# Kernel optimization log

Hardware: AMD Instinct MI355X
Metric: run time of the kernel (lower is better)

Reference implementation:

```python
"""Hybrid bidirectional encoder trunk: 4 interleaved post-norm (DeepNorm) layers.

Layer i uses token mixer (i mod 3): 0 = Fourier (FNet) channel-group mixing,
1 = grouped-query attention with QK RMS-norm and 2-D axial rotary (128-query blocks),
2 = dilated sliding-window attention with three (window, dilation) head groups
combined by softmax denominators. Every layer also cross-attends (4 heads) into
256 memory tokens. One combined input projection per layer yields the mixer's
q/k/v columns, a SiLU gate over [mixer output | memory output] and the memory
queries; one output projection maps the gated concatenation back to D_MODEL.
Residual: h <- LayerNorm(alpha * h + sublayer(h)), alpha = (2*DEPTH)^(1/4).

Inputs:  x (BATCH, SEQ, D_MODEL), mem (BATCH, 256, D_MODEL), parameters.
Output:  (BATCH, SEQ, D_MODEL).
"""
import jax, jax.numpy as jnp
from jax import lax

D_MODEL = 1024
BATCH = 1
SEQ = 16384
DEPTH = 4

N_MIXERS = 3
N_MEM = 256
GRID_W = 64
HEAD_DIM = 64
ROPE_THETA = 10000.0
LN_EPS = 1e-5
RMS_EPS = 1e-6
MASK_VALUE = -1e30

FNET_GROUPS = 4
GQA_Q_HEADS = D_MODEL // HEAD_DIM
GQA_KV_HEADS = GQA_Q_HEADS // 4
Q_BLOCK = 128
DIL_PAIRS = ((128, 1), (512, 4), (2048, 16))
DIL_GROUPS = len(DIL_PAIRS)
DIL_HEADS = D_MODEL // HEAD_DIM
DIL_WIDTH = DIL_GROUPS * DIL_HEADS * HEAD_DIM
MEM_HEADS = 4
MEM_WIDTH = MEM_HEADS * HEAD_DIM
BRANCH_WIDTH = D_MODEL
INNER = BRANCH_WIDTH + MEM_WIDTH
TAIL = INNER + MEM_WIDTH
COLS_A = TAIL
COLS_B = GQA_Q_HEADS * HEAD_DIM + 2 * GQA_KV_HEADS * HEAD_DIM + TAIL
COLS_C = 3 * DIL_WIDTH + TAIL
N_LAYERS_A = (DEPTH + 2) // 3
N_LAYERS_B = (DEPTH + 1) // 3
N_LAYERS_C = DEPTH // 3
DEEPNORM_ALPHA = (2.0 * DEPTH) ** 0.25
DEEPNORM_BETA = (8.0 * DEPTH) ** -0.25


def layer_norm(x, g, b):
    xf = x.astype(jnp.float32)
    mu = jnp.mean(xf, axis=-1, keepdims=True)
    var = jnp.mean(jnp.square(xf - mu), axis=-1, keepdims=True)
    y = (xf - mu) * lax.rsqrt(var + LN_EPS) * g.astype(jnp.float32) + b.astype(jnp.float32)
    return y.astype(x.dtype)


def rms_norm(x, g):
    xf = x.astype(jnp.float32)
    return xf * lax.rsqrt(jnp.mean(jnp.square(xf), axis=-1, keepdims=True) + RMS_EPS) * g.astype(jnp.float32)


def rope_angles(pos, dim):
    inv_freq = ROPE_THETA ** (-(jnp.arange(0, dim, 2, dtype=jnp.float32) / dim))
    return pos.astype(jnp.float32)[:, None] * inv_freq[None, :]


def apply_rope(x, ang):
    x1, x2 = jnp.split(x, 2, axis=-1)
    c = jnp.cos(ang)[:, None, :]
    s = jnp.sin(ang)[:, None, :]
    return jnp.concatenate([x1 * c - x2 * s, x2 * c + x1 * s], axis=-1)


def apply_axial_rope(x, ang_row, ang_col):
    half = x.shape[-1] // 2
    return jnp.concatenate([apply_rope(x[..., :half], ang_row), apply_rope(x[..., half:], ang_col)], axis=-1)


def fourier_mix(h):
    B, S, D = h.shape
    hg = h.astype(jnp.float32).reshape(B, S, FNET_GROUPS, D // FNET_GROUPS)
    y = jnp.fft.fftn(hg, axes=(1, 3), norm="ortho").real
    return y.astype(jnp.float32).reshape(B, S, D)


def gqa_block_attention(q, k, v):
    B, S, Hq, Dh = q.shape
    Hkv = k.shape[2]
    G = Hq // Hkv
    nb = S // Q_BLOCK
    qb = q.reshape(B, nb, Q_BLOCK, Hkv, G, Dh).transpose(1, 0, 3, 4, 2, 5)
    kt = k.transpose(0, 2, 1, 3)
    vt = v.transpose(0, 2, 1, 3)
    scale = Dh ** -0.5

    def one_block(qblk):
        s = jnp.einsum("bhgqd,bhkd->bhgqk", qblk, kt) * scale
        p = jax.nn.softmax(s, axis=-1)
        return jnp.einsum("bhgqk,bhkd->bhgqd", p, vt)

    o = lax.map(one_block, qb)
    return o.transpose(1, 0, 4, 2, 3, 5).reshape(B, S, Hq * Dh)


def dilated_group_attention(q, k, v, dil, side):
    B, S, H, Dh = q.shape
    L = S // dil
    nb = -(-L // side)
    Lp = nb * side

    def to_classes(t):
        t = t.reshape(B, L, dil, H, Dh).transpose(0, 2, 1, 3, 4)
        return jnp.pad(t, ((0, 0), (0, 0), (0, Lp - L), (0, 0), (0, 0)))

    qc, kc, vc = to_classes(q), to_classes(k), to_classes(v)
    qb = qc.reshape(B, dil, nb, side, H, Dh)

    def band(t):
        tp = jnp.pad(t, ((0, 0), (0, 0), (side, side), (0, 0), (0, 0)))
        return jnp.concatenate(
            [tp[:, :, i * side: i * side + Lp].reshape(B, dil, nb, side, H, Dh) for i in range(3)], axis=3)

    kb, vb = band(kc), band(vc)
    qi = jnp.arange(side)
    kj = jnp.arange(3 * side) - side
    in_window = jnp.abs(kj[None, :] - qi[:, None]) <= side
    kabs = jnp.arange(nb)[:, None] * side + kj[None, :]
    valid = (kabs >= 0) & (kabs < L)
    mask = in_window[None, :, :] & valid[:, None, :]

    s = jnp.einsum("bcnqhd,bcnkhd->bcnhqk", qb, kb) * (Dh ** -0.5)
    s = jnp.where(mask[None, None, :, None, :, :], s, MASK_VALUE)
    lse = jax.nn.logsumexp(s, axis=-1)
    p = jnp.exp(s - lse[..., None])
    o = jnp.einsum("bcnhqk,bcnkhd->bcnqhd", p, vb)
    o = o.reshape(B, dil, Lp, H, Dh)[:, :, :L].transpose(0, 2, 1, 3, 4).reshape(B, S, H, Dh)
    lse = lse.transpose(0, 1, 2, 4, 3).reshape(B, dil, Lp, H)[:, :, :L]
    lse = lse.transpose(0, 2, 1, 3).reshape(B, S, H)
    return o, lse


def memory_attention(qm, mk, mv):
    s = jnp.einsum("bshd,bmhd->bhsm", qm, mk) * (qm.shape[-1] ** -0.5)
    p = jax.nn.softmax(s, axis=-1)
    o = jnp.einsum("bhsm,bmhd->bshd", p, mv)
    return o.reshape(qm.shape[0], qm.shape[1], -1)


def setup_inputs(seed: int = 0) -> dict:
    key = jax.random.key(seed)
    ks = jax.random.split(key, 16)
    f32 = jnp.float32
    w_in_scale = D_MODEL ** -0.5
    return {
        "x": jax.random.normal(ks[0], (BATCH, SEQ, D_MODEL), f32),
        "mem": jax.random.normal(ks[1], (BATCH, N_MEM, D_MODEL), f32),
        "ln_in_g": 1.0 + 0.02 * jax.random.normal(ks[2], (D_MODEL,), f32),
        "ln_in_b": 0.02 * jax.random.normal(ks[3], (D_MODEL,), f32),
        "w_mem_kv": jax.random.normal(ks[4], (D_MODEL, 2 * MEM_WIDTH), f32) * w_in_scale,
        "w_in_a": jax.random.normal(ks[5], (N_LAYERS_A, D_MODEL, COLS_A), f32) * w_in_scale,
        "w_in_b": jax.random.normal(ks[6], (N_LAYERS_B, D_MODEL, COLS_B), f32) * w_in_scale,
        "q_norm_g": 1.0 + 0.02 * jax.random.normal(ks[7], (N_LAYERS_B, HEAD_DIM), f32),
        "k_norm_g": 1.0 + 0.02 * jax.random.normal(ks[8], (N_LAYERS_B, HEAD_DIM), f32),
        "w_in_c": jax.random.normal(ks[9], (N_LAYERS_C, D_MODEL, COLS_C), f32) * w_in_scale,
        "w_out": jax.random.normal(ks[10], (DEPTH, INNER, D_MODEL), f32) * (INNER ** -0.5) * DEEPNORM_BETA,
        "ln_g": 1.0 + 0.02 * jax.random.normal(ks[11], (DEPTH, D_MODEL), f32),
        "ln_b": 0.02 * jax.random.normal(ks[12], (DEPTH, D_MODEL), f32),
    }


def reference(x, mem, ln_in_g, ln_in_b, w_mem_kv, w_in_a, w_in_b, q_norm_g, k_norm_g, w_in_c, w_out, ln_g, ln_b):
    B, S, D = x.shape
    ROWS = S // GRID_W
    t = jnp.arange(S)
    row = jnp.repeat(jnp.arange(ROWS), GRID_W, total_repeat_length=S)
    col = jnp.tile(jnp.arange(GRID_W), ROWS)
    ang_1d = rope_angles(t, HEAD_DIM)
    ang_row = rope_angles(row, HEAD_DIM // 2)
    ang_col = rope_angles(col, HEAD_DIM // 2)

    mkv = jnp.matmul(mem, w_mem_kv).astype(jnp.float32).reshape(B, N_MEM, 2, MEM_HEADS, HEAD_DIM)
    mk, mv = mkv[:, :, 0], mkv[:, :, 1]

    h = layer_norm(x, ln_in_g, ln_in_b)
    qw = GQA_Q_HEADS * HEAD_DIM
    kvw = GQA_KV_HEADS * HEAD_DIM
    for i in range(DEPTH):
        kind = i % N_MIXERS
        j = i // N_MIXERS
        if kind == 0:
            proj = jnp.matmul(h, w_in_a[j]).astype(jnp.float32)
            branch = fourier_mix(h)
        elif kind == 1:
            proj = jnp.matmul(h, w_in_b[j]).astype(jnp.float32)
            q = proj[..., :qw].reshape(B, S, GQA_Q_HEADS, HEAD_DIM)
            k = proj[..., qw:qw + kvw].reshape(B, S, GQA_KV_HEADS, HEAD_DIM)
            v = proj[..., qw + kvw:qw + 2 * kvw].reshape(B, S, GQA_KV_HEADS, HEAD_DIM)
            q = apply_axial_rope(rms_norm(q, q_norm_g[j]), ang_row, ang_col)
            k = apply_axial_rope(rms_norm(k, k_norm_g[j]), ang_row, ang_col)
            branch = gqa_block_attention(q, k, v)
        else:
            proj = jnp.matmul(h, w_in_c[j]).astype(jnp.float32)
            qkv = proj[..., :3 * DIL_WIDTH].reshape(B, S, 3, DIL_GROUPS, DIL_HEADS, HEAD_DIM)
            outs = []
            lses = []
            for g, (window, dil) in enumerate(DIL_PAIRS):
                qg = apply_rope(qkv[:, :, 0, g], ang_1d)
                kg = apply_rope(qkv[:, :, 1, g], ang_1d)
                og, lg = dilated_group_attention(qg, kg, qkv[:, :, 2, g], dil, window // (2 * dil))
                outs.append(og)
                lses.append(lg)
            wts = jax.nn.softmax(jnp.stack(lses, axis=0), axis=0)
            branch = jnp.sum(wts[..., None] * jnp.stack(outs, axis=0), axis=0).reshape(B, S, BRANCH_WIDTH)
        tail = proj[..., proj.shape[-1] - TAIL:]
        gate = tail[..., :INNER]
        qm = tail[..., INNER:].reshape(B, S, MEM_HEADS, HEAD_DIM)
        mem_out = memory_attention(qm, mk, mv)
        y = jnp.concatenate([branch, mem_out], axis=-1) * jax.nn.silu(gate)
        y = jnp.matmul(y.astype(h.dtype), w_out[i])
        h = layer_norm(DEEPNORM_ALPHA * h + y.astype(h.dtype), ln_g[i], ln_b[i])
    return h
```

## Files before the change

### kernel.hip

```cpp
#include <hip/hip_runtime.h>
#include <hip/hip_cooperative_groups.h>
#include <cstdio>
#include <cstdint>
namespace cg = cooperative_groups;

#define DEV __device__ __forceinline__
typedef unsigned short bf16_t;
typedef short bf16x8 __attribute__((ext_vector_type(8)));
typedef float f32x4 __attribute__((ext_vector_type(4)));
typedef unsigned u32x4 __attribute__((ext_vector_type(4)));
typedef unsigned u32x2 __attribute__((ext_vector_type(2)));

constexpr int S_ = 16384, DM = 1024;
constexpr float ALPHA = 1.681792830507429f;
constexpr float C2 = 0.125f * 1.4426950408889634f;
constexpr float LN_EPS = 1e-5f;
constexpr size_t MiB = 1u << 20;
constexpr size_t WS_WA = 2 * MiB, WS_WB = 8 * MiB, WS_WC = 14 * MiB, WS_WO = 35 * MiB, WS_WDFT = 45 * MiB, WS_MKV = 45 * MiB + 512 * 1024;
constexpr size_t WS_XN = 48 * MiB, WS_AR = 80 * MiB;
constexpr int NTHREADS = 512;
constexpr int NSTEPS = 32;
constexpr int LDS_BYTES = 147456;


// ... 45 lines not shown
        float sc = 1.f; if (split_cols) { const int t = colt / split_cols; base += (size_t)t * split_stride; colt -= t * split_cols; if (t == 0) sc = scale0; }
        const int col0 = colt + wc * 32 + 8 * fq, bcol0 = u.pn * BM + wc * 32 + 8 * fq;
        f32x4 bv[2][2];
#pragma unroll
        for (int bj = 0; bj < 2; ++bj)
#pragma unroll
            for (int n = 0; n < 2; ++n) bv[bj][n] = bias ? *(const f32x4*)(bias + bcol0 + bj * HALF + 4 * n) : (f32x4){0.f, 0.f, 0.f, 0.f};
#pragma unroll
        for (int ai = 0; ai < 2; ++ai)
#pragma unroll
            for (int m = 0; m < 4; ++m) { bf16_t* rowp = base + (size_t)(row0 + ai * HALF + m * 16) * ldc + col0;
#pragma unroll
                for (int bj = 0; bj < 2; ++bj) { f32x4 v0 = acc[ai][bj][m][0] + bv[bj][0], v1 = acc[ai][bj][m][1] + bv[bj][1];
                    if (ACT == 1) { f32x2 a = gelu_pk((f32x2){v0[0], v0[1]}), b = gelu_pk((f32x2){v0[2], v0[3]}), c = gelu_pk((f32x2){v1[0], v1[1]}), d = gelu_pk((f32x2){v1[2], v1[3]});
                        v0 = (f32x4){a.x, a.y, b.x, b.y}; v1 = (f32x4){c.x, c.y, d.x, d.y}; }
                    v0 = v0 * sc; v1 = v1 * sc; u32x4 w; w.x = cvt_pk_bf16(v0[0], v0[1]); w.y = cvt_pk_bf16(v0[2], v0[3]); w.z = cvt_pk_bf16(v1[0], v1[1]); w.w = cvt_pk_bf16(v1[2], v1[3]);
                    *(u32x4*)(rowp + bj * HALF) = w; } }
    }
};

struct EpiF32 {
    static constexpr bool PERM = false, AFTER_DRAIN = false;
    float* O; int ldc;
    __device__ __forceinline__ void operator()(const f32x4 (&acc)[2][2][4][2], const Unit& u, int wr, int wc, int fr, int fq) const {
        const int row0 = u.pm * BM + wr * 64 + fr, col0 = u.pn * BM + wc * 32 + 4 * fq;
#pragma unroll
        for (int ai = 0; ai < 2; ++ai)
#pragma unroll
            for (int m = 0; m < 4; ++m) { float* rowp = O + (size_t)(row0 + ai * HALF + m * 16) * ldc + col0;
#pragma unroll
                for (int bj = 0; bj < 2; ++bj)
#pragma unroll
                    for (int n = 0; n < 2; ++n) *(f32x4*)(rowp + bj * HALF + n * 16) = acc[ai][bj][m][n]; }
    }
};
template <class Epi, class Sched, bool ALIGN_EPI = false, bool SP2 = false>
__device__ __forceinline__ void gemm_phase(PG8_LAS unsigned char* lds, const Gemm g, const Sched& S, const Epi& E) {
    int tid_ = threadIdx.x; asm volatile("" : "+v"(tid_)); const int tid = tid_, wid = __builtin_amdgcn_readfirstlane(tid >> 6), lane = tid & 63, wr = wid >> 2, wc = wid & 3, fr = lane & 15, fq = lane >> 4;
    const int K = g.K, nt = K / BK;
    unsigned voffA[2], voffB[2];
#pragma unroll
    for (int i = 0; i < 2; ++i) { int R, C; stage_rc(tid * 16 + i * 8192, R, C); const int Rb = Epi::PERM ? ((R & ~31) + perm32(R & 31)) : R;
        voffA[i] = (unsigned)(R * g.lda + C) * 2u; voffB[i] = (unsigned)(Rb * K + C) * 2u; }
    const size_t kstep = (size_t)(BK * 2);
    const size_t hstepB = (size_t)HALF * K * 2, hstepA = (size_t)HALF * g.lda * 2;
    const size_t tstepA = 2 * hstepA, tstepB = 2 * hstepB;
    const unsigned ldsw = (unsigned)wid * 1024u;
    const int aoff = lds_byte(wr * 64 + fr, fq * 8), boff = lds_byte(wc * 32 + fr, fq * 8);
#define PG8_SA(b, h) (((b) * 2 + (h)) * HTB)
#define PG8_SB(b, h) ((4 + (b) * 2 + (h)) * HTB)
#define PG8_STAGE(bufoff, gbase, voff) do { _Pragma("unroll") for (int _i = 0; _i < 2; ++_i) \
        __builtin_amdgcn_global_load_lds((const unsigned*)((const char*)(gbase) + (voff)[_i]), (PG8_LAS unsigned*)(lds + (bufoff) + ldsw + _i * 8192), 16, 0, 0); } while (0)
#define PG8_LDA(dst, b, h) do { _Pragma("unroll") for (int m = 0; m < 4; ++m) _Pragma("unroll") for (int k = 0; k < 2; ++k) dst[m][k] = *(const PG8_LAS bf16x8*)(lds + PG8_SA(b, h) + aoff + m * 2048 + k * 1024); } while (0)
#define PG8_LDB(dst, b, h) do { _Pragma("unroll") for (int n = 0; n < 2; ++n) _Pragma("unroll") for (int k = 0; k < 2; ++k) dst[n][k] = *(const PG8_LAS bf16x8*)(lds + PG8_SB(b, h) + boff + n * 2048 + k * 1024); } while (0)
#define PG8_MMA(ai, bj, At, Bt) do { __builtin_amdgcn_s_setprio(1); _Pragma("unroll") for (int m = 0; m < 4; ++m) _Pragma("unroll") for (int n = 0; n < 2; ++n) _Pragma("unroll") for (int k = 0; k < 2; ++k) \
        acc[ai][bj][m][n] = __builtin_amdgcn_mfma_f32_16x16x32_bf16(Bt[n][k], At[m][k], acc[ai][bj][m][n], 0, 0, 0); __builtin_amdgcn_s_setprio(0); } while (0)
#define PG8_WAIT_V(n) asm volatile("s_waitcnt vmcnt(" #n ")" ::: "memory")
#define PG8_WAIT_L(n) asm volatile("s_waitcnt lgkmcnt(" #n ")" ::: "memory")
#define PG8_BAR __builtin_amdgcn_s_barrier()
#define PG8_SCHED __builtin_amdgcn_sched_barrier(0)
    Unit cur, nxt; int ui = 0;
    if (!S.next(0, cur)) return;
    f32x4 acc[2][2][4][2];
#pragma unroll
    for (int a = 0; a < 2; ++a)
#pragma unroll
// ... 329 lines not shown
    float* out; unsigned char* ws;
    int s0, s1;
};

DEV float bf2f(bf16_t b) { return __uint_as_float(((unsigned)b) << 16); }
DEV bf16_t f2bf(float f) { unsigned u = __float_as_uint(f); return (bf16_t)((u + 0x7fffu + ((u >> 16) & 1u)) >> 16); }
DEV unsigned pk2(float lo, float hi) { return (unsigned)f2bf(lo) | ((unsigned)f2bf(hi) << 16); }
DEV float wave_sum(float v) {
#pragma unroll
    for (int o = 1; o < 64; o <<= 1) v += __shfl_xor(v, o);
    return v;
}
DEV float silu(float x) { return x / (1.f + __expf(-x)); }
DEV void load8(const bf16_t* p, float* o) {
    u32x4 v = *(const u32x4*)p;
    o[0] = __uint_as_float(v.x << 16); o[1] = __uint_as_float(v.x & 0xffff0000u);
    o[2] = __uint_as_float(v.y << 16); o[3] = __uint_as_float(v.y & 0xffff0000u);
    o[4] = __uint_as_float(v.z << 16); o[5] = __uint_as_float(v.z & 0xffff0000u);
    o[6] = __uint_as_float(v.w << 16); o[7] = __uint_as_float(v.w & 0xffff0000u);
}
DEV void store8(bf16_t* p, const float* o) {
    u32x4 v; v.x = pk2(o[0], o[1]); v.y = pk2(o[2], o[3]); v.z = pk2(o[4], o[5]); v.w = pk2(o[6], o[7]);
    *(u32x4*)p = v;
}
DEV int ltid() { int t = threadIdx.x; asm volatile("" : "+v"(t)); return t; }
#define GTID ((size_t)blockIdx.x * blockDim.x + ltid())
#define GSZ ((size_t)gridDim.x * blockDim.x)

DEV void tconv(const float* src, int K, int Ntot, int ncols, bf16_t* dst, int mode) {
    const size_t total = (size_t)ncols * (K / 8);
    for (size_t idx = GTID; idx < total; idx += GSZ) {
        const int n = (int)(idx % ncols), kc = (int)(idx / ncols);
        int sc = n;
        if (mode == 1 && n < 9216) { const int g = n / 3072, rem = n % 3072, which = rem / 1024, r = rem % 1024; sc = which * 3072 + g * 1024 + r; }
        float v[8];
#pragma unroll
        for (int j = 0; j < 8; ++j) v[j] = src[(size_t)(kc * 8 + j) * Ntot + sc];
        store8(dst + (size_t)n * K + kc * 8, v);
    }
}
DEV void make_wdft(bf16_t* w) {
    for (size_t idx = GTID; idx < 512 * 256; idx += GSZ) {
        const int n = (int)(idx >> 8), c = (int)(idx & 255), which = n >> 8, l = n & 255;
        float s, co; sincospif((float)((l * c) & 255) / 128.f, &s, &co);
        w[idx] = f2bf(which == 0 ? co : -s);
    }
}
DEV void make_mkv(const float* mem, const float* w, bf16_t* MKb, bf16_t* MVp) {
    for (size_t idx = GTID; idx < 256 * 512; idx += GSZ) {
        const int m = (int)(idx >> 9), n = (int)(idx & 511);
        float a = 0.f;
        for (int k = 0; k < 1024; ++k) a += mem[m * 1024 + k] * w[(size_t)k * 512 + n];
        if (n < 256) MKb[m * 256 + n] = f2bf(a);
        else { const int np = n - 256, kt = m >> 5, s = (m >> 4) & 1, wv = m & 15, hi = (wv >> 2) & 1, e = (wv & 3) + 4 * (wv >> 3);
               MVp[((np * 8 + kt) * 2 + s) * 16 + hi * 8 + e] = f2bf(a); }
    }
}
DEV void make_rope1d(float* tab) {
    for (size_t idx = GTID; idx < (size_t)S_ * 32; idx += GSZ) {
        const int t = (int)(idx >> 5), i = (int)(idx & 31);
        const float inv = powf(10000.f, -((float)(2 * i) / 64.f));
        const float a = (float)t * inv;
        tab[idx * 2] = cosf(a); tab[idx * 2 + 1] = sinf(a);
    }
}
DEV void ln_rows(const float* a, const float* y, float alpha, const float* g, const float* b, float* outH, bf16_t* outXN) {
    const int lane = ltid() & 63, wpb = blockDim.x >> 6;
    const int gw = blockIdx.x * wpb + (ltid() >> 6), nw = gridDim.x * wpb;
    for (int row = gw; row < S_; row += nw) {
        f32x4 v[4]; float s = 0.f;
#pragma unroll
        for (int j = 0; j < 4; ++j) {
            v[j] = *(const f32x4*)(a + (size_t)row * DM + j * 256 + lane * 4);
            if (y) { const f32x4 u = *(const f32x4*)(y + (size_t)row * DM + j * 256 + lane * 4); v[j] = v[j] * alpha + u; }
            s += (v[j].x + v[j].y) + (v[j].z + v[j].w);
        }
        const float mean = wave_sum(s) * (1.f / DM); float s2 = 0.f;
#pragma unroll
        for (int j = 0; j < 4; ++j) { v[j] = v[j] - mean; s2 += (v[j].x * v[j].x + v[j].y * v[j].y) + (v[j].z * v[j].z + v[j].w * v[j].w); }
        const float rstd = 1.f / sqrtf(wave_sum(s2) * (1.f / DM) + LN_EPS);
#pragma unroll
        for (int j = 0; j < 4; ++j) {
            const f32x4 gg = *(const f32x4*)(g + j * 256 + lane * 4), bb = *(const f32x4*)(b + j * 256 + lane * 4);
            const f32x4 o = v[j] * rstd * gg + bb;
            *(f32x4*)(outH + (size_t)row * DM + j * 256 + lane * 4) = o;
            u32x2 w; w.x = pk2(o.x, o.y); w.y = pk2(o.z, o.w);
            *(u32x2*)(outXN + (size_t)row * DM + j * 256 + lane * 4) = w;
        }
    }
}
DEV void gemm_simple(const bf16_t* A, int lda, const bf16_t* Bt, int ldb, int M, int N, int K, void* C, int ldc, int f32out) {
    const int lane = ltid() & 63, wpb = blockDim.x >> 6;
    const int gw = blockIdx.x * wpb + (ltid() >> 6), nw = gridDim.x * wpb;
    const int tn = N / 64, tiles = (M / 64) * tn, fr = lane & 15, fq = lane >> 4;
    for (int t = gw; t < tiles; t += nw) {
        const int tm = t / tn, tc = t % tn;
// ... 127 lines not shown
    const int gw = blockIdx.x * wpb + (tid >> 6), nw = gridDim.x * wpb;
    for (int task = gw; task < 128 * 32; task += nw) {
        const int k1 = task >> 5, jt = task & 31, j = jt * 32 + r32, cj = zc(j);
        const bf16_t* tp = T + (size_t)(k1 * 128) * 2048 + cj;
        bf16x8 tr[8], ti[8];
#pragma unroll
        for (int s = 0; s < 8; ++s)
#pragma unroll
            for (int e = 0; e < 8; ++e) { const size_t off = (size_t)(16 * s + 8 * hi + e) * 2048; tr[s][e] = (short)tp[off]; ti[s][e] = (short)tp[off + 256]; }
        f32x16 o[4];
#pragma unroll
        for (int mt = 0; mt < 4; ++mt)
#pragma unroll
            for (int r = 0; r < 16; ++r) o[mt][r] = 0.f;
#pragma unroll
        for (int s = 0; s < 8; ++s)
#pragma unroll
            for (int mt = 0; mt < 4; ++mt) {
                const bf16x8 c = *(const bf16x8*)(Ct + (mt * 32 + r32) * FT_LD + 16 * s + 8 * hi);
                const bf16x8 sn = *(const bf16x8*)(St + (mt * 32 + r32) * FT_LD + 16 * s + 8 * hi);
                o[mt] = __builtin_amdgcn_mfma_f32_32x32x16_bf16(c, tr[s], o[mt], 0, 0, 0);
                o[mt] = __builtin_amdgcn_mfma_f32_32x32x16_bf16(sn, ti[s], o[mt], 0, 0, 0);
            }
#pragma unroll
        for (int mt = 0; mt < 4; ++mt)
#pragma unroll
            for (int r = 0; r < 16; ++r) {
                const int k = k1 + 128 * (mt * 32 + crow16(r, hi));
                BR[(size_t)k * 1024 + j] = f2bf(o[mt][r] * (1.f / 2048.f));
            }
    }
    __syncthreads();
}
DEV void qk_post(bf16_t* PROJ, const float* qg, const float* kg) {
    const size_t total = (size_t)S_ * 20 * 16;
    for (size_t idx = GTID; idx < total; idx += GSZ) {
        const int i = (int)(idx & 15), head = (int)((idx >> 4) % 20), t = (int)((idx >> 4) / 20);
        bf16_t* p = PROJ + (size_t)t * 3072 + head * 64;
        float a1 = bf2f(p[i]), a2 = bf2f(p[16 + i]), b1 = bf2f(p[32 + i]), b2 = bf2f(p[48 + i]);
        float ss = a1 * a1 + a2 * a2 + b1 * b1 + b2 * b2;
        ss += __shfl_xor(ss, 1); ss += __shfl_xor(ss, 2); ss += __shfl_xor(ss, 4); ss += __shfl_xor(ss, 8);
        const float r = 1.f / sqrtf(ss * (1.f / 64.f) + 1e-6f);
        const float* g = head < 16 ? qg : kg;
        a1 *= r * g[i]; a2 *= r * g[16 + i]; b1 *= r * g[32 + i]; b2 *= r * g[48 + i];
        const float frow = (float)(t >> 6), fcol = (float)(t & 63);
        const float sc = head < 16 ? C2 : 1.f;
        const float inv = powf(10000.f, -((float)(2 * i) / 32.f));
        const float ar = frow * inv, ac = fcol * inv;
        const float cr = cosf(ar), sr = sinf(ar), cc = cosf(ac), scn = sinf(ac);
        p[i] = f2bf((a1 * cr - a2 * sr) * sc); p[16 + i] = f2bf((a2 * cr + a1 * sr) * sc);
        p[32 + i] = f2bf((b1 * cc - b2 * scn) * sc); p[48 + i] = f2bf((b2 * cc + b1 * scn) * sc);
    }
}
DEV void attn_naive(const bf16_t* PROJ, bf16_t* BR, float* lds) {
    const int nth = blockDim.x, qblocks = S_ / nth, items = 16 * qblocks;
    float* Ks = lds; float* Vs = lds + 64 * 64;
    for (int it = blockIdx.x; it < items; it += gridDim.x) {
        const int hq = it / qblocks, qb = it % qblocks, kvh = hq >> 2, t = qb * nth + ltid();
        float q[64], o[64]; float m = -1e30f, l = 0.f;
#pragma unroll
        for (int c = 0; c < 8; ++c) load8(PROJ + (size_t)t * 3072 + hq * 64 + c * 8, q + c * 8);
#pragma unroll
        for (int d = 0; d < 64; ++d) o[d] = 0.f;
        for (int k0 = 0; k0 < S_; k0 += 64) {
            __syncthreads();
            for (int e = ltid(); e < 64 * 8; e += nth) {
                const int r = e >> 3, c8 = e & 7; float tmp[8];
                load8(PROJ + (size_t)(k0 + r) * 3072 + 1024 + kvh * 64 + c8 * 8, tmp);
#pragma unroll
                for (int j = 0; j < 8; ++j) Ks[r * 64 + c8 * 8 + j] = tmp[j];
                load8(PROJ + (size_t)(k0 + r) * 3072 + 1280 + kvh * 64 + c8 * 8, tmp);
#pragma unroll
                for (int j = 0; j < 8; ++j) Vs[r * 64 + c8 * 8 + j] = tmp[j];
            }
            __syncthreads();
            for (int r = 0; r < 64; ++r) {
                float s = 0.f;
#pragma unroll
                for (int d = 0; d < 64; d += 4) { const f32x4 kk = *(const f32x4*)(Ks + r * 64 + d); s += q[d] * kk.x + q[d + 1] * kk.y + q[d + 2] * kk.z + q[d + 3] * kk.w; }
                if (s > m) { const float f = exp2f(m - s); l *= f;
#pragma unroll
                    for (int d = 0; d < 64; ++d) o[d] *= f;
                    m = s; }
                const float p = exp2f(s - m); l += p;
#pragma unroll
                for (int d = 0; d < 64; d += 4) { const f32x4 vv = *(const f32x4*)(Vs + r * 64 + d); o[d] += p * vv.x; o[d + 1] += p * vv.y; o[d + 2] += p * vv.z; o[d + 3] += p * vv.w; }
            }
        }
        const float rl = 1.f / l;
#pragma unroll
        for (int d = 0; d < 64; ++d) o[d] *= rl;
#pragma unroll
        for (int c = 0; c < 8; ++c) store8(BR + (size_t)t * 1024 + hq * 64 + c * 8, o + c * 8);
    }
    __syncthreads();
}
DEV void rope_c(bf16_t* QKV, const float* tab) {
    const size_t total = (size_t)S_ * 32;
    for (size_t idx = GTID; idx < total; idx += GSZ) {
        const int hh = (int)(idx & 31), t = (int)(idx >> 5);
        bf16_t* p = QKV + (size_t)t * 3072 + hh * 64;
        float x[64];
#pragma unroll
        for (int c = 0; c < 8; ++c) load8(p + c * 8, x + c * 8);
        const float sc = hh < 16 ? C2 : 1.f;
        const float* tb = tab + (size_t)t * 64;
#pragma unroll
        for (int i = 0; i < 32; ++i) {
            const float c = tb[2 * i], s = tb[2 * i + 1];
            const float a1 = x[i], a2 = x[32 + i];
            x[i] = (a1 * c - a2 * s) * sc; x[32 + i] = (a2 * c + a1 * s) * sc;
        }
#pragma unroll
        for (int c = 0; c < 8; ++c) store8(p + c * 8, x + c * 8);
    }
}
DEV void dil_naive(const bf16_t* QKV, float* OACC, float* ML, int g) {
    const int dil = g == 0 ? 1 : (g == 1 ? 4 : 16);
    const size_t total = (size_t)16 * S_;
    for (size_t idx = GTID; idx < total; idx += GSZ) {
        const int head = (int)(idx >> 14), t = (int)(idx & 16383);
        float q[64], o[64]; float m, l;
#pragma unroll
        for (int c = 0; c < 8; ++c) load8(QKV + (size_t)t * 3072 + head * 64 + c * 8, q + c * 8);
        if (g == 0) { m = -1e30f; l = 0.f;
#pragma unroll
            for (int d = 0; d < 64; ++d) o[d] = 0.f;
        } else {
            m = ML[((size_t)t * 16 + head) * 2]; l = ML[((size_t)t * 16 + head) * 2 + 1];
#pragma unroll
            for (int d = 0; d < 64; d += 4) { const f32x4 v = *(const f32x4*)(OACC + (size_t)t * 1024 + head * 64 + d); o[d] = v.x; o[d + 1] = v.y; o[d + 2] = v.z; o[d + 3] = v.w; }
        }
        for (int mm = -64; mm <= 64; ++mm) {
            const int tk = t + mm * dil;
            if (tk < 0 || tk >= S_) continue;
            const bf16_t* kp = QKV + (size_t)tk * 3072 + 1024 + head * 64;
            float s = 0.f;
#pragma unroll
            for (int c = 0; c < 8; ++c) { float kk[8]; load8(kp + c * 8, kk);
#pragma unroll
                for (int j = 0; j < 8; ++j) s += q[c * 8 + j] * kk[j]; }
            if (s > m) { const float f = exp2f(m - s); l *= f;
#pragma unroll
                for (int d = 0; d < 64; ++d) o[d] *= f;
                m = s; }
            const float p = exp2f(s - m); l += p;
#pragma unroll
            for (int c = 0; c < 8; ++c) { float vv[8]; load8(kp + 1024 + c * 8, vv);
// ... 101 lines not shown
#pragma unroll
        for (int c = 0; c < 8; ++c) load8(TAIL + (size_t)t * ldt + 1280 + mh * 64 + c * 8, q + c * 8);
#pragma unroll
        for (int d = 0; d < 64; ++d) { q[d] *= C2; o[d] = 0.f; }
        for (int mm = 0; mm < 256; ++mm) {
            const float* kp = MKV + (size_t)mm * 512 + mh * 64;
            float s = 0.f;
#pragma unroll
            for (int d = 0; d < 64; ++d) s += q[d] * kp[d];
            if (s > m) { const float f = exp2f(m - s); l *= f;
#pragma unroll
                for (int d = 0; d < 64; ++d) o[d] *= f;
                m = s; }
            const float p = exp2f(s - m); l += p;
#pragma unroll
            for (int d = 0; d < 64; ++d) o[d] += p * kp[256 + d];
        }
        const float rl = 1.f / l;
#pragma unroll
        for (int c = 0; c < 8; ++c) { float gt[8]; load8(TAIL + (size_t)t * ldt + 1024 + mh * 64 + c * 8, gt);
#pragma unroll
            for (int j = 0; j < 8; ++j) o[c * 8 + j] = o[c * 8 + j] * rl * silu(gt[j]); }
#pragma unroll
        for (int c = 0; c < 8; ++c) store8(YIN + (size_t)t * 1280 + 1024 + mh * 64 + c * 8, o + c * 8);
    }
}


#define LAS3 __attribute__((address_space(3)))
DEV void gemm_bf16(unsigned char* lds_raw, const bf16_t* A, int lda, const bf16_t* Bt, int M, int N, int K, bf16_t* C, int ldc, int G, int c) {
    pg8::Gemm g{A, Bt, M, N, K, lda}; pg8::StaticOrder So; So.init(M, N, G, c);
    pg8::EpiBf16<0> E{C, ldc, nullptr, 0, 0, 1.f};
    pg8::gemm_phase<pg8::EpiBf16<0>, pg8::StaticOrder, PG8_ALIGN, PG8_SP2>((LAS3 unsigned char*)lds_raw, g, So, E);
}
DEV void gemm_f32(unsigned char* lds_raw, const bf16_t* A, int lda, const bf16_t* Bt, int M, int N, int K, float* C, int ldc, int G, int c) {
    pg8::Gemm g{A, Bt, M, N, K, lda}; pg8::StaticOrder So; So.init(M, N, G, c);
    pg8::EpiF32 E{C, ldc};
    pg8::gemm_phase<pg8::EpiF32, pg8::StaticOrder, PG8_ALIGN, PG8_SP2>((LAS3 unsigned char*)lds_raw, g, So, E);
}

DEV void gate_fast(const bf16_t* BR, const float* OACC, const float* ML, const bf16_t* TAIL, int ldt, const bf16_t* MKb, const bf16_t* MVp, bf16_t* YIN) {
    if (BR || OACC) {
        const size_t total = (size_t)S_ * 128;
        for (size_t idx = GTID; idx < total; idx += GSZ) {
            const int c = (int)(idx & 127) * 8, t = (int)(idx >> 7);
            float br[8], gt[8];
            if (OACC) {
                const float rl = 1.f / ML[((size_t)t * 16 + (c >> 6)) * 2 + 1];
                const f32x4 a = *(const f32x4*)(OACC + (size_t)t * 1024 + c), b = *(const f32x4*)(OACC + (size_t)t * 1024 + c + 4);
                br[0] = a.x * rl; br[1] = a.y * rl; br[2] = a.z * rl; br[3] = a.w * rl; br[4] = b.x * rl; br[5] = b.y * rl; br[6] = b.z * rl; br[7] = b.w * rl;
            } else load8(BR + (size_t)t * 1024 + c, br);
            load8(TAIL + (size_t)t * ldt + c, gt);
#pragma unroll
            for (int e = 0; e < 8; ++e) br[e] *= silu(gt[e]);
            store8(YIN + (size_t)t * 1280 + c, br);
        }
    }
    const int tid = ltid(), lane = tid & 63, r32 = lane & 31, hi = lane >> 5, wpb = blockDim.x >> 6;
    const int gw = blockIdx.x * wpb + (tid >> 6), nw = gridDim.x * wpb;
    for (int task = gw; task < 512 * 4; task += nw) {
        const int tb = task >> 2, mh = task & 3, t = tb * 32 + r32;
        const bf16_t* trow = TAIL + (size_t)t * ldt;
        bf16x8 qf[4];
#pragma unroll
        for (int ks = 0; ks < 4; ++ks) qf[ks] = *(const bf16x8*)(trow + 1280 + mh * 64 + 16 * ks + 8 * hi);
        f32x16 st[8];
// ... 103 lines not shown
            __builtin_amdgcn_fence(__ATOMIC_RELEASE, "agent");
            asm volatile("s_waitcnt vmcnt(0)" ::: "memory");
            const unsigned og = xb_add(&bar[XB_TOP], 1u);
            const unsigned tg = og / nx;
            if (og + 1u == (tg + 1u) * nx) xb_add(&bar[XB_TOPGEN], 1u);
            else XB_SPIN(xb_ld(&bar[XB_TOPGEN]) == tg, bar);
            __builtin_amdgcn_fence(__ATOMIC_ACQUIRE, "agent");
            xb_add(&bar[XB_XGEN(b.x)], 1u);
            asm volatile("s_waitcnt vmcnt(0)" ::: "memory");
        } else {
            XB_SPIN(xb_ld(&bar[XB_XGEN(b.x)]) == gen, bar);
            __builtin_amdgcn_fence(__ATOMIC_ACQUIRE, "agent");
            asm volatile("s_waitcnt vmcnt(0)" ::: "memory");
        }
    }
    __syncthreads();
}
DEV void seam(const Params& p, unsigned char* lds_raw) {
    unsigned char* w = p.ws; asm volatile("" : "+s"(w));
    XcdBarrier b; b.bar = (unsigned*)(w + 16384); b.st = (volatile LAS unsigned*)((LAS unsigned char*)lds_raw + (LDS_BYTES - 64)); b.x = b.st[2];
    xcd_barrier(b);
}
#define STEP_BEGIN { unsigned char* ws = p.ws; asm volatile("" : "+s"(ws)); float* H = p.out; float* lds = (float*)lds_raw;
#define STEP_END   } seam(p, lds_raw);
#define AR(off) (ws + WS_AR + (size_t)(off) * MiB)
#define P_WtA ((bf16_t*)(ws + WS_WA))
#define P_WtB ((bf16_t*)(ws + WS_WB))
#define P_WtC ((bf16_t*)(ws + WS_WC))
#define P_WtO ((bf16_t*)(ws + WS_WO))
#define P_Wdft ((bf16_t*)(ws + WS_WDFT))
#define P_MKB ((bf16_t*)(ws + WS_MKV))
#define P_MVP ((bf16_t*)(ws + WS_MKV + 131072))
#define P_XN ((bf16_t*)(ws + WS_XN))
#define GC (int)gridDim.x, (int)blockIdx.x
#define LNG (p.ln_g + LAYER * 1024)
#define LNB (p.ln_b + LAYER * 1024)
#define WO (P_WtO + (size_t)LAYER * 1024 * 1280)

template <int LAYER> DEV void layer_A(const Params& p, unsigned char* lds_raw) {
    STEP_BEGIN
        gemm_bf16(lds_raw, P_XN, 1024, P_WtA + (size_t)(LAYER / 3) * 1536 * 1024, S_, 1536, 1024, (bf16_t*)AR(0), 1536, GC);
        if ((gridDim.x & 3) == 0) { const int g = blockIdx.x & 3; gemm_bf16(lds_raw, P_XN + g * 256, 1024, P_Wdft, S_, 512, 256, (bf16_t*)AR(48) + g * 512, 2048, (int)gridDim.x >> 2, (int)blockIdx.x >> 2); }
        else for (int g = 0; g < 4; ++g) gemm_bf16(lds_raw, P_XN + g * 256, 1024, P_Wdft, S_, 512, 256, (bf16_t*)AR(48) + g * 512, 2048, GC);
    STEP_END
    STEP_BEGIN fft_s1_mfma((bf16_t*)AR(48), (bf16_t*)AR(112), lds_raw); STEP_END
    STEP_BEGIN fft_s2_mfma((bf16_t*)AR(112), (bf16_t*)AR(48), lds_raw); STEP_END
    STEP_BEGIN gate_fast((bf16_t*)AR(48), nullptr, nullptr, (bf16_t*)AR(0), 1536, P_MKB, P_MVP, (bf16_t*)AR(80)); STEP_END
    STEP_BEGIN gemm_f32(lds_raw, (bf16_t*)AR(80), 1280, WO, S_, 1024, 1280, (float*)AR(0), 1024, GC); STEP_END
    STEP_BEGIN ln_rows(H, (float*)AR(0), ALPHA, LNG, LNB, H, P_XN); STEP_END
}
template <int LAYER> DEV void layer_B(const Params& p, unsigned char* lds_raw) {
    STEP_BEGIN gemm_bf16(lds_raw, P_XN, 1024, P_WtB, S_, 3072, 1024, (bf16_t*)AR(0), 3072, GC); STEP_END
    STEP_BEGIN qk_post((bf16_t*)AR(0), p.q_norm_g, p.k_norm_g); STEP_END
    STEP_BEGIN
        bf16_t* PROJ = (bf16_t*)AR(0); bf16_t* BR = (bf16_t*)AR(96);
        if (gridDim.x == 256) {
            const attn_body::AttnTensors AT{(const attn_body::bf16*)PROJ, (const attn_body::bf16*)(PROJ + 1024), (const attn_body::bf16*)(PROJ + 1280), (attn_body::bf16*)BR};
            const attn_body::StaticOrder SA((int)gridDim.x, (int)blockIdx.x);
            attn_body::attn_phase<attn_body::StaticOrder>((char*)lds_raw, AT, SA);
        } else attn_naive(PROJ, BR, lds);
    STEP_END
    STEP_BEGIN gate_fast((bf16_t*)AR(96), nullptr, nullptr, (bf16_t*)AR(0) + 1536, 3072, P_MKB, P_MVP, (bf16_t*)AR(128)); STEP_END
    STEP_BEGIN gemm_f32(lds_raw, (bf16_t*)AR(128), 1280, WO, S_, 1024, 1280, (float*)AR(0), 1024, GC); STEP_END
    STEP_BEGIN ln_rows(H, (float*)AR(0), ALPHA, LNG, LNB, H, P_XN); STEP_END
}
template <int LAYER> DEV void layer_C(const Params& p, unsigned char* lds_raw) {
    for (int g = 0; g < 3; ++g) {
        STEP_BEGIN
            gemm_bf16(lds_raw, P_XN, 1024, P_WtC + (size_t)g * 3072 * 1024, S_, 3072, 1024, (bf16_t*)AR(0), 3072, GC);
            if (g == 0) make_rope1d((float*)AR(164));
        STEP_END
        STEP_BEGIN rope_c((bf16_t*)AR(0), (float*)AR(164)); STEP_END
        STEP_BEGIN dil_mfma((bf16_t*)AR(0), (float*)AR(96), (float*)AR(160), g); STEP_END
    }
    STEP_BEGIN gemm_bf16(lds_raw, P_XN, 1024, P_WtC + (size_t)9216 * 1024, S_, 1536, 1024, (bf16_t*)AR(0), 1536, GC); STEP_END
    STEP_BEGIN gate_fast(nullptr, (float*)AR(96), (float*)AR(160), (bf16_t*)AR(0), 1536, P_MKB, P_MVP, (bf16_t*)AR(48)); STEP_END
    STEP_BEGIN gemm_f32(lds_raw, (bf16_t*)AR(48), 1280, WO, S_, 1024, 1280, (float*)AR(96), 1024, GC); STEP_END
    STEP_BEGIN ln_rows(H, (float*)AR(96), ALPHA, LNG, LNB, H, P_XN); STEP_END
}

__global__ void __launch_bounds__(NTHREADS, 2) mk(Params p) {
    extern __shared__ __attribute__((aligned(16))) unsigned char lds_raw[];
    cg::grid_group grid = cg::this_grid();
    volatile LAS unsigned* bst = (volatile LAS unsigned*)((LAS unsigned char*)lds_raw + (LDS_BYTES - 64));
    if (threadIdx.x < 16) bst[threadIdx.x] = 0u;
    __syncthreads();
    { const XcdBarrier b0 = xcd_barrier_post((unsigned*)(p.ws + 16384), bst); if (threadIdx.x == 0) bst[2] = b0.x; }
    __syncthreads();
    STEP_BEGIN
        tconv(p.w_in_a, 1024, 1536, 1536, P_WtA, 0);
        tconv(p.w_in_a + (size_t)1024 * 1536, 1024, 1536, 1536, P_WtA + (size_t)1536 * 1024, 0);
        tconv(p.w_in_b, 1024, 3072, 3072, P_WtB, 0);
        tconv(p.w_in_c, 1024, 10752, 10752, P_WtC, 1);
        for (int i = 0; i < 4; ++i) tconv(p.w_out + (size_t)i * 1280 * 1024, 1280, 1024, 1024, P_WtO + (size_t)i * 1024 * 1280, 0);
        make_wdft(P_Wdft);
        make_mkv(p.mem, p.w_mem_kv, P_MKB, P_MVP);
        ln_rows(p.x, nullptr, 1.f, p.ln_in_g, p.ln_in_b, H, P_XN);
    } grid.sync();
    layer_A<0>(p, lds_raw);
    layer_B<1>(p, lds_raw);
    layer_C<2>(p, lds_raw);
    layer_A<3>(p, lds_raw);
}

extern "C" void kernel_launch(void* const* d_in, const int* in_sizes, int n_in, void* d_out, int out_size, void* d_ws, size_t ws_size, hipStream_t stream) {
    if (n_in != 13 || ws_size < 256 * MiB) { fprintf(stderr, "kernel_launch: unexpected inputs (n_in %d, ws %zu)\n", n_in, ws_size); return; }
    Params p{};
    p.x = (const float*)d_in[0]; p.mem = (const float*)d_in[1]; p.ln_in_g = (const float*)d_in[2]; p.ln_in_b = (const float*)d_in[3];
    p.w_mem_kv = (const float*)d_in[4]; p.w_in_a = (const float*)d_in[5]; p.w_in_b = (const float*)d_in[6]; p.q_norm_g = (const float*)d_in[7];
    p.k_norm_g = (const float*)d_in[8]; p.w_in_c = (const float*)d_in[9]; p.w_out = (const float*)d_in[10]; p.ln_g = (const float*)d_in[11]; p.ln_b = (const float*)d_in[12];
    p.out = (float*)d_out; p.ws = (unsigned char*)d_ws;
    static int grid_blocks = 0;
    if (!grid_blocks) {
        int dev = 0, cus = 0, per_cu = 0;
        hipGetDevice(&dev);
        hipDeviceGetAttribute(&cus, hipDeviceAttributeMultiprocessorCount, dev);
        hipFuncSetAttribute((const void*)mk, hipFuncAttributeMaxDynamicSharedMemorySize, LDS_BYTES);
        hipOccupancyMaxActiveBlocksPerMultiprocessor(&per_cu, (const void*)mk, NTHREADS, LDS_BYTES);
        if (per_cu < 1) per_cu = 1;
        grid_blocks = cus * per_cu;
    }
    p.s0 = 0; p.s1 = NSTEPS;
    hipMemsetAsync(d_ws, 0, 65536, stream);
    void* args[] = {&p};
    hipError_t e = hipLaunchCooperativeKernel((const void*)mk, dim3(grid_blocks), dim3(NTHREADS), args, LDS_BYTES, stream);
    if (e != hipSuccess) fprintf(stderr, "cooperative launch failed: %s (grid %d)\n", hipGetErrorString(e), grid_blocks);
}
```

Baseline: 3.180 ms.

## Fuse 1-D rotary into dilated-attention QKV GEMM epilogue and cache 2-D rope table

```diff
diff --git a/kernel.hip b/kernel.hip
--- a/kernel.hip
+++ b/kernel.hip
@@ -101,6 +101,30 @@
                 for (int bj = 0; bj < 2; ++bj)
 #pragma unroll
                     for (int n = 0; n < 2; ++n) *(f32x4*)(rowp + bj * HALF + n * 16) = acc[ai][bj][m][n]; }
+    }
+};
+struct EpiBf16Rope {
+    static constexpr bool PERM = true, AFTER_DRAIN = false;
+    bf16_t* O; int ldc; const unsigned* rope; float qscale;
+    __device__ __forceinline__ void operator()(const f32x4 (&acc)[2][2][4][2], const Unit& u, int wr, int wc, int fr, int fq) const {
+        const int row0 = u.pm * BM + wr * 64 + fr, col0 = u.pn * BM + wc * 32 + 8 * fq;
+        const bool dorope = u.pn < 8; const float sc = u.pn < 4 ? qscale : 1.f;
+#pragma unroll
+        for (int ai = 0; ai < 2; ++ai)
+#pragma unroll
+            for (int m = 0; m < 4; ++m) { const int row = row0 + ai * HALF + m * 16; bf16_t* rowp = O + (size_t)row * ldc + col0;
+#pragma unroll
+                for (int bj = 0; bj < 2; ++bj) { f32x4 v0 = acc[ai][bj][m][0], v1 = acc[ai][bj][m][1];
+                    if (dorope) {
+                        const int i0 = ((col0 + bj * HALF) & 63) >> 1;
+                        const u32x4 cs = *(const u32x4*)(rope + (size_t)row * 32 + i0);
+                        float c, s, a, b;
+#define ROPE1(W, X1, X2) c = (float)__builtin_bit_cast(_Float16, (unsigned short)((W) & 0xffffu)); s = (float)__builtin_bit_cast(_Float16, (unsigned short)((W) >> 16)); a = X1; b = X2; X1 = (a * c - b * s) * sc; X2 = (b * c + a * s) * sc;
+                        ROPE1(cs.x, v0[0], v0[1]) ROPE1(cs.y, v0[2], v0[3]) ROPE1(cs.z, v1[0], v1[1]) ROPE1(cs.w, v1[2], v1[3])
+#undef ROPE1
+                    }
+                    u32x4 w; w.x = cvt_pk_bf16(v0[0], v0[1]); w.y = cvt_pk_bf16(v0[2], v0[3]); w.z = cvt_pk_bf16(v1[0], v1[1]); w.w = cvt_pk_bf16(v1[2], v1[3]);
+                    *(u32x4*)(rowp + bj * HALF) = w; } }
     }
 };
 template <class Epi, class Sched, bool ALIGN_EPI = false, bool SP2 = false>
@@ -496,7 +520,9 @@
     for (size_t idx = GTID; idx < total; idx += GSZ) {
         const int n = (int)(idx % ncols), kc = (int)(idx / ncols);
         int sc = n;
-        if (mode == 1 && n < 9216) { const int g = n / 3072, rem = n % 3072, which = rem / 1024, r = rem % 1024; sc = which * 3072 + g * 1024 + r; }
+        if (mode == 1 && n < 9216) { const int g = n / 3072, rem = n % 3072, which = rem / 1024, r = rem % 1024, hd = r >> 6, pos = r & 63;
+            const int d = which < 2 ? ((pos & 1) ? 32 + (pos >> 1) : (pos >> 1)) : pos;
+            sc = which * 3072 + g * 1024 + hd * 64 + d; }
         float v[8];
 #pragma unroll
         for (int j = 0; j < 8; ++j) v[j] = src[(size_t)(kc * 8 + j) * Ntot + sc];
@@ -520,12 +546,14 @@
                MVp[((np * 8 + kt) * 2 + s) * 16 + hi * 8 + e] = f2bf(a); }
     }
 }
-DEV void make_rope1d(float* tab) {
+DEV unsigned short f2h(float x) { return __builtin_bit_cast(unsigned short, (_Float16)x); }
+DEV float h2f(unsigned short u) { return (float)__builtin_bit_cast(_Float16, u); }
+DEV void make_rope1d(unsigned* tab) {
     for (size_t idx = GTID; idx < (size_t)S_ * 32; idx += GSZ) {
         const int t = (int)(idx >> 5), i = (int)(idx & 31);
         const float inv = powf(10000.f, -((float)(2 * i) / 64.f));
         const float a = (float)t * inv;
-        tab[idx * 2] = cosf(a); tab[idx * 2 + 1] = sinf(a);
+        tab[idx] = (unsigned)f2h(cosf(a)) | ((unsigned)f2h(sinf(a)) << 16);
     }
 }
 DEV void ln_rows(const float* a, const float* y, float alpha, const float* g, const float* b, float* outH, bf16_t* outXN) {
@@ -719,7 +747,14 @@
     }
     __syncthreads();
 }
-DEV void qk_post(bf16_t* PROJ, const float* qg, const float* kg) {
+DEV void qk_post(bf16_t* PROJ, const float* qg, const float* kg, float* lds) {
+    __syncthreads();
+    for (int e = ltid(); e < 320 * 16; e += blockDim.x) {
+        const int pos = e >> 4, i = e & 15; const float inv = powf(10000.f, -((float)(2 * i) / 32.f));
+        const float a = (float)(pos < 256 ? pos : pos - 256) * inv;
+        lds[2 * e] = cosf(a); lds[2 * e + 1] = sinf(a);
+    }
+    __syncthreads();
     const size_t total = (size_t)S_ * 20 * 16;
     for (size_t idx = GTID; idx < total; idx += GSZ) {
         const int i = (int)(idx & 15), head = (int)((idx >> 4) % 20), t = (int)((idx >> 4) / 20);
@@ -730,14 +765,13 @@
         const float r = 1.f / sqrtf(ss * (1.f / 64.f) + 1e-6f);
         const float* g = head < 16 ? qg : kg;
         a1 *= r * g[i]; a2 *= r * g[16 + i]; b1 *= r * g[32 + i]; b2 *= r * g[48 + i];
-        const float frow = (float)(t >> 6), fcol = (float)(t & 63);
         const float sc = head < 16 ? C2 : 1.f;
-        const float inv = powf(10000.f, -((float)(2 * i) / 32.f));
-        const float ar = frow * inv, ac = fcol * inv;
-        const float cr = cosf(ar), sr = sinf(ar), cc = cosf(ac), scn = sinf(ac);
+        const float cr = lds[2 * (((t >> 6) << 4) + i)], sr = lds[2 * (((t >> 6) << 4) + i) + 1];
+        const float cc = lds[2 * (((256 + (t & 63)) << 4) + i)], scn = lds[2 * (((256 + (t & 63)) << 4) + i) + 1];
         p[i] = f2bf((a1 * cr - a2 * sr) * sc); p[16 + i] = f2bf((a2 * cr + a1 * sr) * sc);
         p[32 + i] = f2bf((b1 * cc - b2 * scn) * sc); p[48 + i] = f2bf((b2 * cc + b1 * scn) * sc);
     }
+    __syncthreads();
 }
 DEV void attn_naive(const bf16_t* PROJ, bf16_t* BR, float* lds) {
     const int nth = blockDim.x, qblocks = S_ / nth, items = 16 * qblocks;
@@ -781,26 +815,6 @@
         for (int c = 0; c < 8; ++c) store8(BR + (size_t)t * 1024 + hq * 64 + c * 8, o + c * 8);
     }
     __syncthreads();
-}
-DEV void rope_c(bf16_t* QKV, const float* tab) {
-    const size_t total = (size_t)S_ * 32;
-    for (size_t idx = GTID; idx < total; idx += GSZ) {
-        const int hh = (int)(idx & 31), t = (int)(idx >> 5);
-        bf16_t* p = QKV + (size_t)t * 3072 + hh * 64;
-        float x[64];
-#pragma unroll
-        for (int c = 0; c < 8; ++c) load8(p + c * 8, x + c * 8);
-        const float sc = hh < 16 ? C2 : 1.f;
-        const float* tb = tab + (size_t)t * 64;
-#pragma unroll
-        for (int i = 0; i < 32; ++i) {
-            const float c = tb[2 * i], s = tb[2 * i + 1];
-            const float a1 = x[i], a2 = x[32 + i];
-            x[i] = (a1 * c - a2 * s) * sc; x[32 + i] = (a2 * c + a1 * s) * sc;
-        }
-#pragma unroll
-        for (int c = 0; c < 8; ++c) store8(p + c * 8, x + c * 8);
-    }
 }
 DEV void dil_naive(const bf16_t* QKV, float* OACC, float* ML, int g) {
     const int dil = g == 0 ? 1 : (g == 1 ? 4 : 16);
@@ -968,6 +982,11 @@
     pg8::Gemm g{A, Bt, M, N, K, lda}; pg8::StaticOrder So; So.init(M, N, G, c);
     pg8::EpiBf16<0> E{C, ldc, nullptr, 0, 0, 1.f};
     pg8::gemm_phase<pg8::EpiBf16<0>, pg8::StaticOrder, PG8_ALIGN, PG8_SP2>((LAS3 unsigned char*)lds_raw, g, So, E);
+}
+DEV void gemm_bf16_rope(unsigned char* lds_raw, const bf16_t* A, int lda, const bf16_t* Bt, int M, int N, int K, bf16_t* C, int ldc, const unsigned* rope, int G, int c) {
+    pg8::Gemm g{A, Bt, M, N, K, lda}; pg8::StaticOrder So; So.init(M, N, G, c);
+    pg8::EpiBf16Rope E{C, ldc, rope, C2};
+    pg8::gemm_phase<pg8::EpiBf16Rope, pg8::StaticOrder, PG8_ALIGN, PG8_SP2>((LAS3 unsigned char*)lds_raw, g, So, E);
 }
 DEV void gemm_f32(unsigned char* lds_raw, const bf16_t* A, int lda, const bf16_t* Bt, int M, int N, int K, float* C, int ldc, int G, int c) {
     pg8::Gemm g{A, Bt, M, N, K, lda}; pg8::StaticOrder So; So.init(M, N, G, c);
@@ -1137,6 +1156,7 @@
 #define P_MKB ((bf16_t*)(ws + WS_MKV))
 #define P_MVP ((bf16_t*)(ws + WS_MKV + 131072))
 #define P_XN ((bf16_t*)(ws + WS_XN))
+#define P_ROPE ((unsigned*)(ws + 46 * MiB))
 #define GC (int)gridDim.x, (int)blockIdx.x
 #define LNG (p.ln_g + LAYER * 1024)
 #define LNB (p.ln_b + LAYER * 1024)
@@ -1156,7 +1176,7 @@
 }
 template <int LAYER> DEV void layer_B(const Params& p, unsigned char* lds_raw) {
     STEP_BEGIN gemm_bf16(lds_raw, P_XN, 1024, P_WtB, S_, 3072, 1024, (bf16_t*)AR(0), 3072, GC); STEP_END
-    STEP_BEGIN qk_post((bf16_t*)AR(0), p.q_norm_g, p.k_norm_g); STEP_END
+    STEP_BEGIN qk_post((bf16_t*)AR(0), p.q_norm_g, p.k_norm_g, lds); STEP_END
     STEP_BEGIN
         bf16_t* PROJ = (bf16_t*)AR(0); bf16_t* BR = (bf16_t*)AR(96);
         if (gridDim.x == 256) {
@@ -1171,11 +1191,7 @@
 }
 template <int LAYER> DEV void layer_C(const Params& p, unsigned char* lds_raw) {
     for (int g = 0; g < 3; ++g) {
-        STEP_BEGIN
-            gemm_bf16(lds_raw, P_XN, 1024, P_WtC + (size_t)g * 3072 * 1024, S_, 3072, 1024, (bf16_t*)AR(0), 3072, GC);
-            if (g == 0) make_rope1d((float*)AR(164));
-        STEP_END
-        STEP_BEGIN rope_c((bf16_t*)AR(0), (float*)AR(164)); STEP_END
+        STEP_BEGIN gemm_bf16_rope(lds_raw, P_XN, 1024, P_WtC + (size_t)g * 3072 * 1024, S_, 3072, 1024, (bf16_t*)AR(0), 3072, P_ROPE, GC); STEP_END
         STEP_BEGIN dil_mfma((bf16_t*)AR(0), (float*)AR(96), (float*)AR(160), g); STEP_END
     }
     STEP_BEGIN gemm_bf16(lds_raw, P_XN, 1024, P_WtC + (size_t)9216 * 1024, S_, 1536, 1024, (bf16_t*)AR(0), 1536, GC); STEP_END
@@ -1199,6 +1215,7 @@
         tconv(p.w_in_c, 1024, 10752, 10752, P_WtC, 1);
         for (int i = 0; i < 4; ++i) tconv(p.w_out + (size_t)i * 1280 * 1024, 1280, 1024, 1024, P_WtO + (size_t)i * 1024 * 1280, 0);
         make_wdft(P_Wdft);
+        make_rope1d(P_ROPE);
         make_mkv(p.mem, p.w_mem_kv, P_MKB, P_MVP);
         ln_rows(p.x, nullptr, 1.f, p.ln_in_g, p.ln_in_b, H, P_XN);
     } grid.sync();
```

Result: faster. 3.010 ms (-5.3%).
